# Kernel tuning notes

Measured on AMD Instinct MI355X. Metric: run time of the kernel, lower is better.

## Reference

```python
import jax, jax.numpy as jnp
from jax import lax

D_MODEL = 2048
BATCH = 1
SEQ = 8192
DEPTH = 4

N_A_LAYERS = DEPTH // 2
N_B_LAYERS = DEPTH - N_A_LAYERS
EPS = 1e-6
MOD_INIT = 0.1
N_MOD = 6

CHUNK = 128
SGU_WIDTH = 2 * D_MODEL
SGU_GROUPS = 16
SGU_GROUP_DIM = SGU_WIDTH // SGU_GROUPS

D_FF = 11 * D_MODEL // 4
CONV_W = 3

N_HEADS = 16
HEAD_DIM = D_MODEL // N_HEADS
N_KV = 4
GROUP = N_HEADS // N_KV
N_BRANCH = 3
N_KV_TENSORS = 2 * N_BRANCH
CMP_LEN = 32
CMP_STRIDE = 16
SLC_LEN = 64
SLC_TOPK = 16
N_FORCED_LOCAL = 2
WINDOW = 512
Q_BLOCK = 128
NEG_INF = -1e30
FORCE_BONUS = 1e4


def alibi_slopes():
    h = jnp.arange(1, N_HEADS + 1, dtype=jnp.float32)
    return (2.0 ** (-8.0 * h / N_HEADS)).reshape(N_KV, GROUP)


def rms_norm(x, gain):
    xf = x.astype(jnp.float32)
    y = xf * lax.rsqrt(jnp.mean(xf * xf, axis=-1, keepdims=True) + EPS)
    return (y * gain.astype(jnp.float32)).astype(x.dtype)


def adaln(c, w, b, n):
    m = jax.nn.silu(c) @ w + b
    return jnp.split(m[:, None, :], n, axis=-1)


def modulate(x, gain, shift, scale):
    return rms_norm(x, gain) * (1 + scale) + shift


def masked_softmax(s, valid):
    s = jnp.where(valid, s, NEG_INF)
    m = jnp.max(s, axis=-1, keepdims=True)
    e = jnp.where(valid, jnp.exp(s - m), 0.0)
    return e / jnp.maximum(jnp.sum(e, axis=-1, keepdims=True), 1e-30)


def conv_ffn(h, w_up, conv_w, conv_b, w_down):
    T = h.shape[1]
    z = h @ w_up
    zp = jnp.pad(z, ((0, 0), (CONV_W - 1, 0), (0, 0)))
    z = conv_b + sum(conv_w[k] * zp[:, k:k + T] for k in range(CONV_W))
    a, v = jnp.split(z, 2, axis=-1)
    return (jax.nn.silu(a) * v) @ w_down


def chunked_sgu(h, w_in, v_gain, w_s, b_s, w_out):
    B, T, _ = h.shape
    u, v = jnp.split(jax.nn.gelu(h @ w_in), 2, axis=-1)
    v = rms_norm(v, v_gain).reshape(B, T // CHUNK, CHUNK, SGU_GROUPS, SGU_GROUP_DIM)
    w_causal = jnp.where(jnp.tril(jnp.ones((CHUNK, CHUNK), dtype=bool)), w_s, 0.0)
    sv = jnp.einsum('gts,bnsgc->bntgc', w_causal, v) + b_s.T[:, :, None]
    return (u * sv.reshape(B, T, SGU_WIDTH)) @ w_out


def nsa_shared_kv(x, c, gain, mod_w, mod_b, w_kv, cmp_pos, cmp_w1, cmp_w2, k_gain):
    B, T, _ = x.shape
    shift, scale = adaln(c, mod_w, mod_b, 2)
    h = modulate(x, gain, shift, scale)
    kv = (h @ w_kv).reshape(B, T, N_KV_TENSORS, N_KV, HEAD_DIM)
    n_cmp = T // CMP_STRIDE - 1

    def compress(t, i):
        s = t.reshape(B, T // CMP_STRIDE, CMP_STRIDE, N_KV, HEAD_DIM)
        blocks = jnp.concatenate([s[:, :-1], s[:, 1:]], axis=2) + cmp_pos[i][:, None, :]
        flat = blocks.transpose(0, 1, 3, 2, 4).reshape(B, n_cmp, N_KV, CMP_LEN * HEAD_DIM)
        return jax.nn.gelu(flat @ cmp_w1[i]) @ cmp_w2[i]

    k_cmp = rms_norm(compress(kv[:, :, 0], 0), k_gain[0])
    v_cmp = compress(kv[:, :, 1], 1)
    k_slc = rms_norm(kv[:, :, 2], k_gain[1])
    v_slc = kv[:, :, 3]
    k_win = rms_norm(kv[:, :, 4], k_gain[2])
    v_win = kv[:, :, 5]
    return (k_cmp, v_cmp, k_slc, v_slc, k_win, v_win)


def nsa_attention(h, kv, w_in, q_gain, w_o):
    k_cmp, v_cmp, k_slc, v_slc, k_win, v_win = kv
    B, T, _ = h.shape
    f32 = jnp.float32
    proj = h @ w_in
    q = rms_norm(proj[..., :N_HEADS * HEAD_DIM].reshape(B, T, N_KV, GROUP, HEAD_DIM), q_gain)
    gates = jax.nn.sigmoid(proj[..., N_HEADS * HEAD_DIM:].astype(f32)).reshape(B, T, N_BRANCH, N_KV, GROUP)
    sl = alibi_slopes()[None, :, :, None, None]
    scale = HEAD_DIM ** -0.5
    n_cmp = k_cmp.shape[1]
    n_slc = T // SLC_LEN
    top_k = min(SLC_TOPK, n_slc)
    cmp_start = jnp.arange(n_cmp) * CMP_STRIDE
    cmp_end = cmp_start + CMP_LEN - 1
    blk = jnp.arange(n_slc)
    slc_start = blk * SLC_LEN
    overlap = ((cmp_start[:, None] < slc_start[None, :] + SLC_LEN)
               & (cmp_start[:, None] + CMP_LEN > slc_start[None, :])).astype(f32)
    k_blocks = k_slc.reshape(B, n_slc, SLC_LEN, N_KV, HEAD_DIM).transpose(0, 3, 1, 2, 4)
    v_blocks = v_slc.reshape(B, n_slc, SLC_LEN, N_KV, HEAD_DIM).transpose(0, 3, 1, 2, 4)
    k_win_p = jnp.pad(k_win, ((0, 0), (WINDOW, 0), (0, 0), (0, 0)))
    v_win_p = jnp.pad(v_win, ((0, 0), (WINDOW, 0), (0, 0), (0, 0)))
    b_ix = jnp.arange(B)[:, None, None, None]
    g_ix = jnp.arange(N_KV)[None, :, None, None]
    tok = jnp.arange(SLC_LEN)
    n_sel = top_k * SLC_LEN

    def query_block(qb):
        t0 = qb * Q_BLOCK
        qi = lax.dynamic_slice_in_dim(q, t0, Q_BLOCK, axis=1)
        gi = lax.dynamic_slice_in_dim(gates, t0, Q_BLOCK, axis=1)
        t = t0 + jnp.arange(Q_BLOCK)
        d_cmp = t[:, None] - cmp_end[None, :]
        s = jnp.einsum('bqgrd,bngd->bgrqn', qi, k_cmp, preferred_element_type=f32) * scale - sl * d_cmp
        p_cmp = masked_softmax(s, d_cmp >= 0)
        o_cmp = jnp.einsum('bgrqn,bngd->bqgrd', p_cmp, v_cmp.astype(f32))
        imp = jnp.einsum('bgrqn,ns->bgqs', p_cmp, overlap)
        cur = (t // SLC_LEN)[:, None]
        forced = (blk[None, :] == 0) | ((blk[None, :] <= cur) & (blk[None, :] > cur - N_FORCED_LOCAL))
        imp = jnp.where(forced, imp + FORCE_BONUS, imp)
        imp = jnp.where(blk[None, :] <= cur, imp, NEG_INF)
        _, idx = lax.top_k(imp, top_k)
        ks = k_blocks[b_ix, g_ix, idx].reshape(B, N_KV, Q_BLOCK, n_sel, HEAD_DIM)
        vs = v_blocks[b_ix, g_ix, idx].reshape(B, N_KV, Q_BLOCK, n_sel, HEAD_DIM)
        d_slc = (t[None, None, :, None, None] - (idx[..., None] * SLC_LEN + tok)).reshape(B, N_KV, 1, Q_BLOCK, n_sel)
        s = jnp.einsum('bqgrd,bgqkd->bgrqk', qi, ks, preferred_element_type=f32) * scale - sl * d_slc
        p = masked_softmax(s, d_slc >= 0)
        o_slc = jnp.einsum('bgrqk,bgqkd->bqgrd', p, vs.astype(f32))
        kw = lax.dynamic_slice_in_dim(k_win_p, t0, Q_BLOCK + WINDOW, axis=1)
        vw = lax.dynamic_slice_in_dim(v_win_p, t0, Q_BLOCK + WINDOW, axis=1)
        sp = t0 - WINDOW + jnp.arange(Q_BLOCK + WINDOW)
        d_win = t[:, None] - sp[None, :]
        valid = (d_win >= 0) & (d_win < WINDOW) & (sp[None, :] >= 0)
        s = jnp.einsum('bqgrd,bkgd->bgrqk', qi, kw, preferred_element_type=f32) * scale - sl * d_win
        p = masked_softmax(s, valid)
        o_win = jnp.einsum('bgrqk,bkgd->bqgrd', p, vw.astype(f32))
        g = gi[..., None]
        return g[:, :, 0] * o_cmp + g[:, :, 1] * o_slc + g[:, :, 2] * o_win

    out = lax.map(query_block, jnp.arange(T // Q_BLOCK))
    out = out.transpose(1, 0, 2, 3, 4, 5).reshape(B, T, N_HEADS * HEAD_DIM).astype(h.dtype)
    return out @ w_o


def setup_inputs(seed: int = 0) -> dict:
    key = jax.random.key(seed)
    ks = jax.random.split(key, 32)
    f32 = jnp.float32

    def dense(k, shape, fan_in, mult=1.0):
        return jax.random.normal(k, shape, f32) * (mult * fan_in ** -0.5)

    def near_one(k, shape):
        return 1.0 + 0.02 * jax.random.normal(k, shape, f32)

    def small(k, shape):
        return 0.02 * jax.random.normal(k, shape, f32)

    gate_offset = jnp.zeros((N_MOD, D_MODEL), f32).at[jnp.array([2, 5])].set(1.0).reshape(N_MOD * D_MODEL)
    return {
        'x': jax.random.normal(ks[0], (BATCH, SEQ, D_MODEL), f32),
        'c': jax.random.normal(ks[1], (BATCH, D_MODEL), f32),
        'mod_w': dense(ks[2], (DEPTH, D_MODEL, N_MOD * D_MODEL), D_MODEL, MOD_INIT),
        'mod_b': small(ks[3], (DEPTH, N_MOD * D_MODEL)) + gate_offset,
        'norm_gain': near_one(ks[4], (DEPTH, 2, D_MODEL)),
        'ffn_w_up': dense(ks[5], (DEPTH, D_MODEL, 2 * D_FF), D_MODEL),
        'ffn_conv_w': dense(ks[6], (DEPTH, CONV_W, 2 * D_FF), CONV_W),
        'ffn_conv_b': small(ks[7], (DEPTH, 2 * D_FF)),
        'ffn_w_down': dense(ks[8], (DEPTH, D_FF, D_MODEL), D_FF),
        'sgu_w_in': dense(ks[9], (N_A_LAYERS, D_MODEL, 2 * SGU_WIDTH), D_MODEL),
        'sgu_v_gain': near_one(ks[10], (N_A_LAYERS, SGU_WIDTH)),
        'sgu_w_s': dense(ks[11], (N_A_LAYERS, SGU_GROUPS, CHUNK, CHUNK), CHUNK),
        'sgu_b_s': near_one(ks[12], (N_A_LAYERS, SGU_GROUPS, CHUNK)),
        'sgu_w_out': dense(ks[13], (N_A_LAYERS, SGU_WIDTH, D_MODEL), SGU_WIDTH),
        'kv_gain': near_one(ks[14], (D_MODEL,)),
        'kv_mod_w': dense(ks[15], (D_MODEL, 2 * D_MODEL), D_MODEL, MOD_INIT),
        'kv_mod_b': small(ks[16], (2 * D_MODEL,)),
        'w_kv': dense(ks[17], (D_MODEL, N_KV_TENSORS * N_KV * HEAD_DIM), D_MODEL),
        'cmp_pos': 0.5 * jax.random.normal(ks[18], (2, CMP_LEN, HEAD_DIM), f32),
        'cmp_w1': dense(ks[19], (2, CMP_LEN * HEAD_DIM, HEAD_DIM), CMP_LEN * HEAD_DIM),
        'cmp_w2': dense(ks[20], (2, HEAD_DIM, HEAD_DIM), HEAD_DIM),
        'k_gain': near_one(ks[21], (N_BRANCH, HEAD_DIM)),
        'nsa_w_in': dense(ks[22], (N_B_LAYERS, D_MODEL, N_HEADS * HEAD_DIM + N_BRANCH * N_HEADS), D_MODEL),
        'nsa_q_gain': near_one(ks[23], (N_B_LAYERS, HEAD_DIM)),
        'nsa_w_o': dense(ks[24], (N_B_LAYERS, N_HEADS * HEAD_DIM, D_MODEL), N_HEADS * HEAD_DIM),
    }


def reference(x, c, mod_w, mod_b, norm_gain, ffn_w_up, ffn_conv_w, ffn_conv_b, ffn_w_down,
              sgu_w_in, sgu_v_gain, sgu_w_s, sgu_b_s, sgu_w_out,
              kv_gain, kv_mod_w, kv_mod_b, w_kv, cmp_pos, cmp_w1, cmp_w2, k_gain,
              nsa_w_in, nsa_q_gain, nsa_w_o):
    shared_kv = None
    for layer in range(DEPTH):
        if layer == N_A_LAYERS:
            shared_kv = nsa_shared_kv(x, c, kv_gain, kv_mod_w, kv_mod_b, w_kv, cmp_pos, cmp_w1, cmp_w2, k_gain)
        sh1, sc1, g1, sh2, sc2, g2 = adaln(c, mod_w[layer], mod_b[layer], N_MOD)
        h = modulate(x, norm_gain[layer, 0], sh1, sc1)
        if layer < N_A_LAYERS:
            a = layer
            y = chunked_sgu(h, sgu_w_in[a], sgu_v_gain[a], sgu_w_s[a], sgu_b_s[a], sgu_w_out[a])
        else:
            bl = layer - N_A_LAYERS
            y = nsa_attention(h, shared_kv, nsa_w_in[bl], nsa_q_gain[bl], nsa_w_o[bl])
        x = x + g1 * y
        h = modulate(x, norm_gain[layer, 1], sh2, sc2)
        x = x + g2 * conv_ffn(h, ffn_w_up[layer], ffn_conv_w[layer], ffn_conv_b[layer], ffn_w_down[layer])
    return x
```

## Files before the change

kernel.hip:

```cpp
#include <hip/hip_runtime.h>
#include <cstdio>
#include <cstdint>
namespace pg8 {
#define PG8_LAS __attribute__((address_space(3)))
typedef unsigned short bf16_t;
typedef short bf16x8 __attribute__((ext_vector_type(8)));
typedef float f32x4 __attribute__((ext_vector_type(4)));
typedef unsigned u32x4 __attribute__((ext_vector_type(4)));
constexpr int BM = 256, BK = 64, HALF = 128, HTB = HALF * BK * 2  , STAGE_BYTES = 8 * HTB, NXCD = 8, WGM = 8;

__host__ __device__ __forceinline__ int lds_byte(int r, int c) { const int st = (r >> 4) * 2 + (c >> 5), rr = r & 15, cc = c & 31, ob = rr * 64 + cc * 2; return st * 1024 + (ob ^ (((ob >> 9) & 1) << 5)); }
__host__ __device__ __forceinline__ void stage_rc(int b, int& R, int& C) { const int st = b / 1024, sb = b % 1024, swz = sb ^ (((sb >> 9) & 1) << 5); R = (st >> 1) * 16 + swz / 64; C = (st & 1) * 32 + (swz % 64) / 2; }
__host__ __device__ __forceinline__ int perm32(int rho) { const int n = rho >> 4, i = rho & 15; return 8 * (i >> 2) + 4 * n + (i & 3); }

struct Unit { int pm, pn; };
struct Gemm { const bf16_t* A; const bf16_t* Bt; int M, N, K; };

struct StaticOrder {
    int nM, nN, nwg, G, c;
    __host__ __device__ void init(int M, int N, int G_, int c_) { nM = M / BM; nN = N / BM; nwg = nM * nN; G = G_; c = c_; }
    __host__ __device__ bool next(int i, Unit& u) const {
        const long L = (long)i * G + c; if (L >= nwg) return false;
        int wgid = (int)L; { const int q = nwg / NXCD, r = nwg % NXCD, xcd = wgid % NXCD, off = wgid / NXCD; wgid = (xcd < r ? xcd * (q + 1) : r * (q + 1) + (xcd - r) * q) + off; }
        const int nig = WGM * nN, gid = wgid / nig, fm = gid * WGM, gsz = (nM - fm) < WGM ? (nM - fm) : WGM;
// ... 295 lines not shown
        if (old + 1u == (gen + 1u) * nloc) {
            __builtin_amdgcn_fence(__ATOMIC_RELEASE, "agent");
            asm volatile("s_waitcnt vmcnt(0)" ::: "memory");
            const unsigned og = xb_add(&bar[XB_TOP], 1u);
            const unsigned tg = og / nx;
            if (og + 1u == (tg + 1u) * nx) xb_add(&bar[XB_TOPGEN], 1u);
            else XB_SPIN(xb_ld(&bar[XB_TOPGEN]) == tg, bar);
            __builtin_amdgcn_fence(__ATOMIC_ACQUIRE, "agent");
            xb_add(&bar[XB_XGEN(b.x)], 1u);
            asm volatile("s_waitcnt vmcnt(0)" ::: "memory");
        } else {
            XB_SPIN(xb_ld(&bar[XB_XGEN(b.x)]) == gen, bar);
            __builtin_amdgcn_fence(__ATOMIC_ACQUIRE, "agent");
            asm volatile("s_waitcnt vmcnt(0)" ::: "memory");
        }
    }
    __syncthreads();
}

struct Frame {
    LAS unsigned char* lds;
    int tid, lane, wave;
    int vcu, G;
    unsigned char* ws;
};
__device__ __forceinline__ const float* in_ptr(const Frame& F, int i) {
    const volatile LAS unsigned* p = (const volatile LAS unsigned*)(F.lds + LDSCTL_OFF) + 2 * i;
    const unsigned lo = __builtin_amdgcn_readfirstlane(p[0]), hi = __builtin_amdgcn_readfirstlane(p[1]);
    return (const float*)(((unsigned long long)hi << 32) | lo);
}
__device__ __forceinline__ float wave_sum(float v) {
#pragma unroll
    for (int o = 1; o < 64; o <<= 1) v += __shfl_xor(v, o);
    return v;
}
__device__ __forceinline__ float wave_max(float v) {
#pragma unroll
    for (int o = 1; o < 64; o <<= 1) v = fmaxf(v, __shfl_xor(v, o));
    return v;
}

__device__ __forceinline__ void p0_transpose_item(const float* W, int ldw, int K, int N, bf16* WT, LAS float* scr, int item, int lane) {
    const int nblk = N / 32, kb = item / nblk, nb = item % nblk, k0 = 64 * kb, n0 = 32 * nb;
#pragma unroll 8
    for (int i = 0; i < 32; ++i) { const int kk = 2 * i + (lane >> 5); scr[kk * 33 + (lane & 31)] = W[(size_t)(k0 + kk) * ldw + n0 + (lane & 31)]; }
    LDS_WAIT(); asm volatile("" ::: "memory");
    const int c = lane & 7;
#pragma unroll
    for (int j = 0; j < 4; ++j) { const int n = (lane >> 3) + 8 * j; const LAS float* s = scr + (8 * c) * 33 + n;
        v4u o; o.x = pk2(s[0 * 33], s[1 * 33]); o.y = pk2(s[2 * 33], s[3 * 33]); o.z = pk2(s[4 * 33], s[5 * 33]); o.w = pk2(s[6 * 33], s[7 * 33]);
        *(GAS v4u*)(WT + (size_t)(n0 + n) * K + k0 + 8 * c) = o; }
    LDS_WAIT(); asm volatile("" ::: "memory");
}
__device__ __forceinline__ void p0_gemv_item(Frame& F, int it) {
    const float* W; const float* bias; float* out; int N; int col0;
    if (it < 192) { const int l = it / 48, cb = it % 48; W = in_ptr(F, 2) + (size_t)l * D * NMOD; N = NMOD; bias = in_ptr(F, 3) + l * NMOD; out = (float*)(F.ws + WS_MODS) + l * NMOD; col0 = cb * 256; }
    else { const int cb = it - 192; W = in_ptr(F, 15); N = 4096; bias = in_ptr(F, 16); out = (float*)(F.ws + WS_KVMOD); col0 = cb * 256; }
    const float* c = in_ptr(F, 1);
    f32x4 acc = (f32x4){0.f, 0.f, 0.f, 0.f};
    const float* wp = W + (size_t)(F.wave * 256) * N + col0 + 4 * F.lane;
#pragma unroll 8
    for (int k = 0; k < 256; ++k) { const float cv = c[F.wave * 256 + k]; const float s = silu_f(cv); const f32x4 w = *(const GAS f32x4*)(wp + (size_t)k * N); acc += s * w; }
    LAS float* red = (LAS float*)F.lds;
    *(LAS f32x4*)(red + F.wave * 256 + 4 * F.lane) = acc;
    __syncthreads();
    if (F.tid < 256) { float s = bias[col0 + F.tid];
#pragma unroll
        for (int w = 0; w < 8; ++w) s += red[w * 256 + F.tid];
        out[col0 + F.tid] = s; }
    __syncthreads();
}
__device__ __forceinline__ void p0_posb_item(Frame& F, int i) {
    const float* pos = in_ptr(F, 18) + i * 4096; const float* W1 = in_ptr(F, 19) + (size_t)i * 4096 * 128;
    float a0 = 0.f, a1 = 0.f;
    for (int k = F.wave * 512; k < F.wave * 512 + 512; ++k) { const float p = pos[k]; a0 += p * W1[k * 128 + F.lane]; a1 += p * W1[k * 128 + 64 + F.lane]; }
    LAS float* red = (LAS float*)F.lds;
    red[F.wave * 128 + F.lane] = a0; red[F.wave * 128 + 64 + F.lane] = a1;
    __syncthreads();
    if (F.tid < 128) { float s = 0.f;
#pragma unroll
        for (int w = 0; w < 8; ++w) s += red[w * 128 + F.tid];
        ((float*)(F.ws + WS_POSB))[i * 128 + F.tid] = s; }
    __syncthreads();
}
__device__ __forceinline__ void p0_prologue(Frame& F) {
    for (int it = F.vcu; it < 210; it += F.G) { if (it < 208) p0_gemv_item(F, it); else p0_posb_item(F, it - 208); }
    { const float* ws_ = in_ptr(F, 11); bf16* o = (bf16*)(F.ws + WS_WSB);
      for (int i = F.vcu * 512 + F.tid; i < 2 * 16 * 128 * 128; i += F.G * 512) { const int s = i & 127, t = (i >> 7) & 127; o[i] = (s <= t) ? (bf16)f2bf(ws_[i]) : (bf16)0; } }
    { const float* wi = in_ptr(F, 22); bf16* o = (bf16*)(F.ws + WS_WGT);
      for (int i = F.vcu * 512 + F.tid; i < 2 * 48 * D; i += F.G * 512) { const int k = i & (D - 1), c = (i >> 11) % 48, b = i / (48 * D); o[i] = (bf16)f2bf(wi[(size_t)b * D * NQG + (size_t)k * NQG + 2048 + c]); } }
    LAS float* scr = (LAS float*)(F.lds + RING_OFF + F.wave * 16384);
    const int gw = F.vcu * NWAVES + F.wave, NGW = F.G * NWAVES;
    constexpr int I_SGIN = (D / 64) * (2 * SGW / 32), I_SGOUT = (SGW / 64) * (D / 32), I_UP = (D / 64) * (DFF2 / 32), I_DOWN = (DFF / 64) * (D / 32);
    constexpr int I_KV = (D / 64) * (NKVC / 32), I_Q = (D / 64) * (D / 32), I_O = I_Q;
    constexpr int I_W1 = (4096 / 64) * (128 / 32), I_W2 = (128 / 64) * (128 / 32);
    constexpr int NITEMS = 2 * I_SGIN + 2 * I_SGOUT + 4 * I_UP + 4 * I_DOWN + I_KV + 2 * I_Q + 2 * I_O + 2 * I_W1 + 2 * I_W2;
    for (int it = gw; it < NITEMS; it += NGW) {
        int r = it;
        if (r < 2 * I_SGIN) { const int a = r / I_SGIN; r -= a * I_SGIN; p0_transpose_item(in_ptr(F, 9) + (size_t)a * D * 2 * SGW, 2 * SGW, D, 2 * SGW, (bf16*)(F.ws + WS_WT_SGIN) + (size_t)a * 2 * SGW * D, scr, r, F.lane); continue; } r -= 2 * I_SGIN;
        if (r < 2 * I_SGOUT) { const int a = r / I_SGOUT; r -= a * I_SGOUT; p0_transpose_item(in_ptr(F, 13) + (size_t)a * SGW * D, D, SGW, D, (bf16*)(F.ws + WS_WT_SGOUT) + (size_t)a * D * SGW, scr, r, F.lane); continue; } r -= 2 * I_SGOUT;
        if (r < 4 * I_UP) { const int a = r / I_UP; r -= a * I_UP; p0_transpose_item(in_ptr(F, 5) + (size_t)a * D * DFF2, DFF2, D, DFF2, (bf16*)(F.ws + WS_WT_UP) + (size_t)a * DFF2 * D, scr, r, F.lane); continue; } r -= 4 * I_UP;
        if (r < 4 * I_DOWN) { const int a = r / I_DOWN; r -= a * I_DOWN; p0_transpose_item(in_ptr(F, 8) + (size_t)a * DFF * D, D, DFF, D, (bf16*)(F.ws + WS_WT_DOWN) + (size_t)a * D * DFF, scr, r, F.lane); continue; } r -= 4 * I_DOWN;
        if (r < I_KV) { p0_transpose_item(in_ptr(F, 17), NKVC, D, NKVC, (bf16*)(F.ws + WS_WT_KV), scr, r, F.lane); continue; } r -= I_KV;
        if (r < 2 * I_Q) { const int a = r / I_Q; r -= a * I_Q; p0_transpose_item(in_ptr(F, 22) + (size_t)a * D * NQG, NQG, D, D, (bf16*)(F.ws + WS_WT_Q) + (size_t)a * D * D, scr, r, F.lane); continue; } r -= 2 * I_Q;
        if (r < 2 * I_O) { const int a = r / I_O; r -= a * I_O; p0_transpose_item(in_ptr(F, 24) + (size_t)a * D * D, D, D, D, (bf16*)(F.ws + WS_WT_O) + (size_t)a * D * D, scr, r, F.lane); continue; } r -= 2 * I_O;
        if (r < 2 * I_W1) { const int a = r / I_W1; r -= a * I_W1; p0_transpose_item(in_ptr(F, 19) + (size_t)a * 4096 * 128, 128, 4096, 128, (bf16*)(F.ws + WS_W1T) + (size_t)a * 128 * 4096, scr, r, F.lane); continue; } r -= 2 * I_W1;
        { const int a = r / I_W2; r -= a * I_W2; p0_transpose_item(in_ptr(F, 20) + (size_t)a * 128 * 128, 128, 128, 128, (bf16*)(F.ws + WS_W2T) + (size_t)a * 128 * 128, scr, r, F.lane); }
    }
}

template <bool DUAL>
__device__ __forceinline__ void rowmod_phase(Frame& F, const float* x, const float* gain, const float* shift, const float* scale, bf16* out,
                                             const float* gain2, const float* shift2, const float* scale2, bf16* out2) {
    const int gw = F.vcu * NWAVES + F.wave, NGW = F.G * NWAVES;
    f32x4 ca[8], cb[8], ca2[8], cb2[8];
#pragma unroll
    for (int j = 0; j < 8; ++j) { const int c = 4 * F.lane + 256 * j;
        const f32x4 g = *(const GAS f32x4*)(gain + c), sc = *(const GAS f32x4*)(scale + c); ca[j] = g * (sc + 1.0f); cb[j] = *(const GAS f32x4*)(shift + c);
        if (DUAL) { const f32x4 g2 = *(const GAS f32x4*)(gain2 + c), sc2 = *(const GAS f32x4*)(scale2 + c); ca2[j] = g2 * (sc2 + 1.0f); cb2[j] = *(const GAS f32x4*)(shift2 + c); } }
    for (int m = gw; m < T; m += NGW) {
        const GAS f32x4* xr = (const GAS f32x4*)(x + (size_t)m * D) + F.lane;
        f32x4 v[8]; float s = 0.f;
#pragma unroll
        for (int j = 0; j < 8; ++j) { v[j] = xr[64 * j]; s += (v[j].x * v[j].x + v[j].y * v[j].y) + (v[j].z * v[j].z + v[j].w * v[j].w); }
        const float rstd = 1.0f / sqrtf(wave_sum(s) * (1.0f / D) + EPS);
        GAS v2u* o8 = (GAS v2u*)(out + (size_t)m * D) + F.lane;
#pragma unroll
        for (int j = 0; j < 8; ++j) { const f32x4 y = v[j] * rstd * ca[j] + cb[j]; v2u w; w.x = pk2(y.x, y.y); w.y = pk2(y.z, y.w); o8[64 * j] = w; }
        if (DUAL) { GAS v2u* p8 = (GAS v2u*)(out2 + (size_t)m * D) + F.lane;
#pragma unroll
            for (int j = 0; j < 8; ++j) { const f32x4 y = v[j] * rstd * ca2[j] + cb2[j]; v2u w; w.x = pk2(y.x, y.y); w.y = pk2(y.z, y.w); p8[64 * j] = w; } }
    }
}

__device__ __forceinline__ void colss_phase(Frame& F) {
    const bf16* VT = (const bf16*)(F.ws + WS_VT); float* SSP = (float*)(F.ws + WS_SSP);
    LAS float* red = (LAS float*)F.lds;
    for (int it = F.vcu; it < 512; it += F.G) {
        const int tb = it >> 5, cb = it & 31; const int t0 = tb * 512 + 8 * F.lane;
        float a[8];
#pragma unroll
        for (int e = 0; e < 8; ++e) a[e] = 0.f;
#pragma unroll 4
        for (int i = 0; i < 16; ++i) { const v4u v = *(const GAS v4u*)(VT + (size_t)(cb * 128 + F.wave * 16 + i) * T + t0);
            const unsigned w[4] = {v.x, v.y, v.z, v.w};
#pragma unroll
            for (int q = 0; q < 4; ++q) { const float lo = bflo(w[q]), hi = bfhi(w[q]); a[2 * q] += lo * lo; a[2 * q + 1] += hi * hi; } }
#pragma unroll
        for (int e = 0; e < 8; ++e) red[F.wave * 512 + 8 * F.lane + e] = a[e];
        __syncthreads();
        { float s = 0.f;
#pragma unroll
          for (int w = 0; w < 8; ++w) s += red[w * 512 + F.tid];
          SSP[(size_t)cb * T + tb * 512 + F.tid] = s; }
        __syncthreads();
    }
}
__device__ __forceinline__ void spatial_phase(Frame& F, int a) {
    const bf16* Wc = (const bf16*)(F.ws + WS_WSB) + (size_t)a * 16 * 128 * 128; const float* vgain = in_ptr(F, 10) + a * SGW; const float* bs = in_ptr(F, 12) + a * 16 * 128;
    const bf16* VT = (const bf16*)(F.ws + WS_VT); const bf16* U = (const bf16*)(F.ws + WS_U); bf16* US = (bf16*)(F.ws + WS_US); const float* SSP = (const float*)(F.ws + WS_SSP);
    LAS float* rsl = (LAS float*)F.lds;
    const int wr = F.wave >> 2, wc = F.wave & 3, fr = F.lane & 15, fq = F.lane >> 4;
    for (int unit = F.vcu; unit < 64 * 16; unit += F.G) {
        const int n = unit >> 4, g = unit & 15;
        __syncthreads();
        if (F.tid < 128) { float ss = 0.f;
#pragma unroll 8
            for (int cb = 0; cb < 32; ++cb) ss += SSP[(size_t)cb * T + n * 128 + F.tid];
            rsl[F.tid] = 1.0f / sqrtf(ss * (1.0f / SGW) + EPS); }
        __syncthreads();
        f32x4 acc[4][4];
#pragma unroll
        for (int mi = 0; mi < 4; ++mi)
#pragma unroll
            for (int ni = 0; ni < 4; ++ni) acc[mi][ni] = (f32x4){0.f, 0.f, 0.f, 0.f};
#pragma unroll
        for (int ks = 0; ks < 4; ++ks) {
            if (ks * 32 > wr * 64 + 63) continue;
            float rs[8];
#pragma unroll
            for (int j = 0; j < 8; ++j) rs[j] = rsl[ks * 32 + 8 * fq + j];
            bf16x8 af[4], bfr[4];
#pragma unroll
            for (int mi = 0; mi < 4; ++mi) { const v4u w = *(const GAS v4u*)(Wc + ((size_t)(g * 128 + wr * 64 + mi * 16 + fr) * 128 + ks * 32 + 8 * fq));
                v4u o; o.x = pk2(bflo(w.x) * rs[0], bfhi(w.x) * rs[1]); o.y = pk2(bflo(w.y) * rs[2], bfhi(w.y) * rs[3]); o.z = pk2(bflo(w.z) * rs[4], bfhi(w.z) * rs[5]); o.w = pk2(bflo(w.w) * rs[6], bfhi(w.w) * rs[7]);
                af[mi] = __builtin_bit_cast(bf16x8, o); }
#pragma unroll
            for (int ni = 0; ni < 4; ++ni) bfr[ni] = *(const GAS bf16x8*)(VT + (size_t)(g * 256 + wc * 64 + ni * 16 + fr) * T + n * 128 + ks * 32 + 8 * fq);
#pragma unroll
            for (int mi = 0; mi < 4; ++mi)
#pragma unroll
                for (int ni = 0; ni < 4; ++ni) acc[mi][ni] = __builtin_amdgcn_mfma_f32_16x16x32_bf16(bfr[ni], af[mi], acc[mi][ni], 0, 0, 0);
        }
#pragma unroll
        for (int mi = 0; mi < 4; ++mi) { const int t = wr * 64 + mi * 16 + fr; const float bt = bs[g * 128 + t]; const size_t ro = (size_t)(n * 128 + t) * SGW;
#pragma unroll
            for (int ni = 0; ni < 4; ++ni) { const int cc = g * 256 + wc * 64 + ni * 16 + 4 * fq;
                const v2u uu = *(const GAS v2u*)(U + ro + cc); const f32x4 gv = *(const GAS f32x4*)(vgain + cc); const f32x4 val = acc[mi][ni] * gv + bt;
                v2u o; o.x = pk2(bflo(uu.x) * val.x, bfhi(uu.x) * val.y); o.y = pk2(bflo(uu.y) * val.z, bfhi(uu.y) * val.w);
                *(GAS v2u*)(US + ro + cc) = o; } }
    }
}

__device__ __forceinline__ void convgate_phase(Frame& F, int layer) {
    const bf16* Z = (const bf16*)(F.ws + WS_Z); bf16* Gb = (bf16*)(F.ws + WS_G);
    const float* cw = in_ptr(F, 6) + (size_t)layer * 3 * DFF2; const float* cbv = in_ptr(F, 7) + (size_t)layer * DFF2;
    const int gw = F.vcu * NWAVES + F.wave, NGW = F.G * NWAVES;
    for (int it = gw; it < 11 * 256; it += NGW) {
        const int cc = it % 11, rc = it / 11; const int j0 = cc * 512 + 8 * F.lane, t0 = rc * 32;
        float wa[3][8], wv[3][8], ba[8], bv[8];
#pragma unroll
        for (int k = 0; k < 3; ++k)
#pragma unroll
            for (int e = 0; e < 8; ++e) { wa[k][e] = cw[k * DFF2 + j0 + e]; wv[k][e] = cw[k * DFF2 + DFF + j0 + e]; }
#pragma unroll
        for (int e = 0; e < 8; ++e) { ba[e] = cbv[j0 + e]; bv[e] = cbv[DFF + j0 + e]; }
        float a1[8], a2[8], v1[8], v2[8];
#pragma unroll
        for (int e = 0; e < 8; ++e) { a1[e] = 0.f; a2[e] = 0.f; v1[e] = 0.f; v2[e] = 0.f; }
        if (t0 > 0) {
            const v4u pa1 = *(const GAS v4u*)(Z + (size_t)(t0 - 1) * DFF2 + j0), pa2 = *(const GAS v4u*)(Z + (size_t)(t0 - 2) * DFF2 + j0);
            const v4u pv1 = *(const GAS v4u*)(Z + (size_t)(t0 - 1) * DFF2 + DFF + j0), pv2 = *(const GAS v4u*)(Z + (size_t)(t0 - 2) * DFF2 + DFF + j0);
            const unsigned xa1[4] = {pa1.x, pa1.y, pa1.z, pa1.w}, xa2[4] = {pa2.x, pa2.y, pa2.z, pa2.w}, xv1[4] = {pv1.x, pv1.y, pv1.z, pv1.w}, xv2[4] = {pv2.x, pv2.y, pv2.z, pv2.w};
#pragma unroll
            for (int q = 0; q < 4; ++q) { a1[2 * q] = bflo(xa1[q]); a1[2 * q + 1] = bfhi(xa1[q]); a2[2 * q] = bflo(xa2[q]); a2[2 * q + 1] = bfhi(xa2[q]);
                v1[2 * q] = bflo(xv1[q]); v1[2 * q + 1] = bfhi(xv1[q]); v2[2 * q] = bflo(xv2[q]); v2[2 * q + 1] = bfhi(xv2[q]); }
        }
#pragma unroll 2
        for (int t = t0; t < t0 + 32; ++t) {
            const v4u pa = *(const GAS v4u*)(Z + (size_t)t * DFF2 + j0), pv = *(const GAS v4u*)(Z + (size_t)t * DFF2 + DFF + j0);
            const unsigned xa[4] = {pa.x, pa.y, pa.z, pa.w}, xv[4] = {pv.x, pv.y, pv.z, pv.w};
            float a0[8], v0[8], o[8];
#pragma unroll
            for (int q = 0; q < 4; ++q) { a0[2 * q] = bflo(xa[q]); a0[2 * q + 1] = bfhi(xa[q]); v0[2 * q] = bflo(xv[q]); v0[2 * q + 1] = bfhi(xv[q]); }
#pragma unroll
            for (int e = 0; e < 8; ++e) { const float av = ba[e] + wa[0][e] * a2[e] + wa[1][e] * a1[e] + wa[2][e] * a0[e]; const float vv = bv[e] + wv[0][e] * v2[e] + wv[1][e] * v1[e] + wv[2][e] * v0[e];
                o[e] = silu_f(av) * vv; a2[e] = a1[e]; a1[e] = a0[e]; v2[e] = v1[e]; v1[e] = v0[e]; }
            v4u w; w.x = pk2(o[0], o[1]); w.y = pk2(o[2], o[3]); w.z = pk2(o[4], o[5]); w.w = pk2(o[6], o[7]);
            *(GAS v4u*)(Gb + (size_t)t * DFF + j0) = w;
        }
    }
}

constexpr int CP_RED = 0, CP_H1 = 65536, CP_SSP = CP_H1 + 16 * 136 * 2, CP_END = CP_SSP + 8 * 16 * 4;
static_assert(CP_END <= RING_BYTES, "compress LDS");
__device__ __forceinline__ void kvpost_phase(Frame& F) {
    bf16* KV = (bf16*)(F.ws + WS_KV); const float* kg = in_ptr(F, 21);
    const int gw = F.vcu * NWAVES + F.wave, NGW = F.G * NWAVES;
    const int lane = F.lane, fr = lane & 15, fq = lane >> 4, w = F.wave;
    for (int t = gw; t < T; t += NGW) {
#pragma unroll
        for (int q = 0; q < 2; ++q) { const int tensor = q ? 4 : 2; bf16* p = KV + (size_t)t * NKVC + tensor * 512 + 8 * lane;
            const v4u v = *(const GAS v4u*)p; const unsigned wv[4] = {v.x, v.y, v.z, v.w}; float x[8]; float ss = 0.f;
#pragma unroll
            for (int e = 0; e < 4; ++e) { x[2 * e] = bflo(wv[e]); x[2 * e + 1] = bfhi(wv[e]); ss += x[2 * e] * x[2 * e] + x[2 * e + 1] * x[2 * e + 1]; }
            ss += __shfl_xor(ss, 1); ss += __shfl_xor(ss, 2); ss += __shfl_xor(ss, 4); ss += __shfl_xor(ss, 8);
            const float rs = 1.0f / sqrtf(ss * (1.0f / HD) + EPS); const float* gp = kg + (q ? 2 : 1) * HD + ((8 * lane) & 127);
            v4u o; o.x = pk2(x[0] * rs * gp[0], x[1] * rs * gp[1]); o.y = pk2(x[2] * rs * gp[2], x[3] * rs * gp[3]); o.z = pk2(x[4] * rs * gp[4], x[5] * rs * gp[5]); o.w = pk2(x[6] * rs * gp[6], x[7] * rs * gp[7]);
            *(GAS v4u*)p = o; }
    }
    const float* posb = (const float*)(F.ws + WS_POSB);
    LAS f32x4* red = (LAS f32x4*)(F.lds + CP_RED); LAS bf16* h1 = (LAS bf16*)(F.lds + CP_H1); LAS float* ssp = (LAS float*)(F.lds + CP_SSP);
    for (int it = F.vcu; it < 256; it += F.G) {
        const int i = it >> 7, g = (it >> 5) & 3, n0 = (it & 31) * 16;
        const bf16* W1T = (const bf16*)(F.ws + WS_W1T) + (size_t)i * 128 * 4096; const bf16* W2T = (const bf16*)(F.ws + WS_W2T) + (size_t)i * 128 * 128;
        int nrow = n0 + fr; if (nrow > NCMP - 1) nrow = NCMP - 1;
        f32x4 acc[8];
#pragma unroll
        for (int ni = 0; ni < 8; ++ni) acc[ni] = (f32x4){0.f, 0.f, 0.f, 0.f};
#pragma unroll 2
        for (int ks = 0; ks < 16; ++ks) { const int l = 4 * w + (ks >> 2), d0 = (ks & 3) * 32;
            const bf16x8 a = *(const GAS bf16x8*)(KV + (size_t)(16 * nrow + l) * NKVC + i * 512 + g * 128 + d0 + 8 * fq);
            bf16x8 b[8];
#pragma unroll
            for (int ni = 0; ni < 8; ++ni) b[ni] = *(const GAS bf16x8*)(W1T + (size_t)(ni * 16 + fr) * 4096 + (16 * w + ks) * 32 + 8 * fq);
#pragma unroll
            for (int ni = 0; ni < 8; ++ni) acc[ni] = __builtin_amdgcn_mfma_f32_16x16x32_bf16(a, b[ni], acc[ni], 0, 0, 0); }
#pragma unroll
        for (int ni = 0; ni < 8; ++ni) red[(w * 8 + ni) * 64 + lane] = acc[ni];
        __syncthreads();
        { const int e = F.tid, ni = e >> 6, l2 = e & 63; f32x4 v = red[ni * 64 + l2];
#pragma unroll
          for (int ww = 1; ww < 8; ++ww) v += red[(ww * 8 + ni) * 64 + l2];
          const int col = ni * 16 + (l2 & 15); const float pb = posb[i * 128 + col];
#pragma unroll
          for (int q = 0; q < 4; ++q) h1[(4 * (l2 >> 4) + q) * 136 + col] = (bf16)f2bf(pg8::gelu_tanh(v[q] + pb)); }
        __syncthreads();
        f32x4 acc2 = (f32x4){0.f, 0.f, 0.f, 0.f};
#pragma unroll
        for (int k2 = 0; k2 < 4; ++k2) { const bf16x8 a = *(const LAS bf16x8*)(h1 + fr * 136 + k2 * 32 + 8 * fq); const bf16x8 b = *(const GAS bf16x8*)(W2T + (size_t)(16 * w + fr) * 128 + k2 * 32 + 8 * fq);
            acc2 = __builtin_amdgcn_mfma_f32_16x16x32_bf16(a, b, acc2, 0, 0, 0); }
        if (i == 0) {
            float sq[4];
// ... 463 lines not shown
}

struct Args { const float* in[25]; float* out; unsigned char* ws; int ph_lo, ph_hi; };
constexpr int NPHASES = 37;
__global__ void __launch_bounds__(NWAVES * 64, 2) yoco_fwd(Args args) {
    extern __shared__ __attribute__((aligned(16))) unsigned char lds[];
    Frame F;
    F.lds = (LAS unsigned char*)lds;
    F.tid = threadIdx.x; F.lane = F.tid & 63; F.wave = __builtin_amdgcn_readfirstlane(F.tid >> 6);
    F.G = gridDim.x; { const int bx = blockIdx.x; F.vcu = (F.G % 8 == 0) ? (bx % 8) * (F.G / 8) + bx / 8 : bx; }
    F.ws = args.ws;
    for (int u = F.tid; u < (LDS_BYTES - LDSCTL_OFF) / 4; u += NWAVES * 64) ((LAS unsigned*)(F.lds + LDSCTL_OFF))[u] = 0u;
    __syncthreads();
    if (F.tid < 27) { const unsigned long long pv = F.tid < 25 ? (unsigned long long)args.in[F.tid] : (F.tid == 25 ? (unsigned long long)args.out : (unsigned long long)args.ws);
        volatile LAS unsigned* p = (volatile LAS unsigned*)(F.lds + LDSCTL_OFF) + 2 * F.tid; p[0] = (unsigned)pv; p[1] = (unsigned)(pv >> 32); }
    __syncthreads();
#if MK_ONE_LAUNCH
    constexpr int lo = 0, hi = NPHASES;
#else
    const int lo = args.ph_lo, hi = args.ph_hi;
#endif
    if (hi - lo > 1) { XcdBarrier b0 = xcd_barrier_post((unsigned*)((gu32*)args.ws + CW_BAR), (volatile LAS unsigned*)(F.lds + MISC_OFF) + 8); (void)b0; }
    int pc = 0;
#define PH_BEGIN if (lo <= pc && pc < hi) { unsigned char* ws = (unsigned char*)in_ptr(F, 26); F.ws = ws; \
    { int t_ = threadIdx.x; asm volatile("" : "+v"(t_)); F.tid = t_; F.lane = t_ & 63; F.wave = __builtin_amdgcn_readfirstlane(t_ >> 6); }
#define PH_END } { const bool both_ = (lo <= pc && pc + 1 < hi); ++pc; if (both_) { XcdBarrier bar; bar.bar = (unsigned*)((gu32*)in_ptr(F, 26) + CW_BAR); bar.x = xb_xcc_id(); bar.st = (volatile LAS unsigned*)(F.lds + MISC_OFF) + 8; xcd_barrier(bar); } }
#define P_HB ((bf16*)(ws + WS_H))
#define P_HKV ((bf16*)(ws + WS_HKV))
#define P_XA ((float*)(ws + WS_XA))
#define P_XB ((float*)(ws + WS_XB))
#define P_MODS ((const float*)(ws + WS_MODS) + (size_t)layer * NMOD)
#define P_NG (in_ptr(F, 4) + (size_t)layer * 2 * D)
#define P_XIN (layer == 0 ? in_ptr(F, 0) : (const float*)P_XB)
#define P_XOUT (layer == DEPTH - 1 ? (float*)in_ptr(F, 25) : P_XB)
#define P_RING (F.lds + RING_OFF)
#ifndef REP_P0
#define REP_P0 1
#endif
#ifndef REP_ATTN
#define REP_ATTN 1
#endif
#ifndef REP_GEMM
#define REP_GEMM 1
#endif
#ifndef REP_MISC
#define REP_MISC 1
#endif
#if REP_GEMM == 2
#define GEMM_CALL(EPI, g, S, E) do { pg8::gemm_phase<EPI, pg8::StaticOrder, PG8_ALIGN, PG8_SP2>(P_RING, g, S, E, F.tid); pg8::gemm_phase<EPI, pg8::StaticOrder, PG8_ALIGN, PG8_SP2>(P_RING, g, S, E, F.tid); } while (0)
#else
#define GEMM_CALL(EPI, g, S, E) pg8::gemm_phase<EPI, pg8::StaticOrder, PG8_ALIGN, PG8_SP2>(P_RING, g, S, E, F.tid)
#endif

    PH_BEGIN for (int rep_ = 0; rep_ < REP_P0; ++rep_) { p0_prologue(F); __syncthreads(); } PH_END

    for (int layer = 0; layer < DEPTH; ++layer) {
        PH_BEGIN
            const float* mods = P_MODS;
            if (layer == NA) { const float* kvm = (const float*)(ws + WS_KVMOD); rowmod_phase<true>(F, P_XIN, P_NG, mods, mods + D, P_HB, in_ptr(F, 14), kvm, kvm + D, P_HKV); }
            else rowmod_phase<false>(F, P_XIN, P_NG, mods, mods + D, P_HB, nullptr, nullptr, nullptr, nullptr);
        PH_END
        if (layer < NA) {
            PH_BEGIN
                const bf16* Wt = (const bf16*)(ws + WS_WT_SGIN) + (size_t)layer * 2 * SGW * D;
                { pg8::Gemm g{P_HB, Wt, T, SGW, D}; pg8::StaticOrder S; S.init(T, SGW, F.G, (int)blockIdx.x); pg8::EpiBf16<1> E{(bf16*)(ws + WS_U), SGW};
                  GEMM_CALL(pg8::EpiBf16<1>, g, S, E); }
                { pg8::Gemm g{Wt + (size_t)SGW * D, P_HB, SGW, T, D}; pg8::StaticOrder S; S.init(SGW, T, F.G, (int)blockIdx.x); pg8::EpiBf16<1> E{(bf16*)(ws + WS_VT), T};
                  GEMM_CALL(pg8::EpiBf16<1>, g, S, E); }
            PH_END
            PH_BEGIN for (int rep_ = 0; rep_ < REP_MISC; ++rep_) colss_phase(F); PH_END
            PH_BEGIN for (int rep_ = 0; rep_ < REP_MISC; ++rep_) spatial_phase(F, layer); PH_END
            PH_BEGIN
                { pg8::Gemm g{(const bf16*)(ws + WS_US), (const bf16*)(ws + WS_WT_SGOUT) + (size_t)layer * D * SGW, T, D, SGW}; pg8::StaticOrder S; S.init(T, D, F.G, (int)blockIdx.x);
                  pg8::EpiResid E{P_XIN, P_XA, D, P_MODS + 2 * D};
                  GEMM_CALL(pg8::EpiResid, g, S, E); }
            PH_END
        } else {
            if (layer == NA) {
                PH_BEGIN
                    { pg8::Gemm g{P_HKV, (const bf16*)(ws + WS_WT_KV), T, NKVC, D}; pg8::StaticOrder S; S.init(T, NKVC, F.G, (int)blockIdx.x); pg8::EpiBf16<0> E{(bf16*)(ws + WS_KV), NKVC};
                      GEMM_CALL(pg8::EpiBf16<0>, g, S, E); }
                PH_END
                PH_BEGIN kvpost_phase(F); PH_END
            }
            PH_BEGIN
                { pg8::Gemm g{P_HB, (const bf16*)(ws + WS_WT_Q) + (size_t)(layer - NA) * D * D, T, D, D}; pg8::StaticOrder S; S.init(T, D, F.G, (int)blockIdx.x); pg8::EpiBf16<0> E{(bf16*)(ws + WS_Q), D};
                  GEMM_CALL(pg8::EpiBf16<0>, g, S, E); }
                for (int rep_ = 0; rep_ < REP_MISC; ++rep_) gates_phase(F, layer - NA);
            PH_END
            PH_BEGIN for (int rep_ = 0; rep_ < REP_ATTN; ++rep_) attn_phase(F, layer - NA); PH_END
            PH_BEGIN
                { pg8::Gemm g{(const bf16*)(ws + WS_ATT), (const bf16*)(ws + WS_WT_O) + (size_t)(layer - NA) * D * D, T, D, D}; pg8::StaticOrder S; S.init(T, D, F.G, (int)blockIdx.x);
                  pg8::EpiResid E{P_XIN, P_XA, D, P_MODS + 2 * D};
                  GEMM_CALL(pg8::EpiResid, g, S, E); }
            PH_END
        }
        PH_BEGIN { const float* mods = P_MODS; rowmod_phase<false>(F, P_XA, P_NG + D, mods + 3 * D, mods + 4 * D, P_HB, nullptr, nullptr, nullptr, nullptr); } PH_END
        PH_BEGIN
            { pg8::Gemm g{P_HB, (const bf16*)(ws + WS_WT_UP) + (size_t)layer * DFF2 * D, T, DFF2, D}; pg8::StaticOrder S; S.init(T, DFF2, F.G, (int)blockIdx.x); pg8::EpiBf16<0> E{(bf16*)(ws + WS_Z), DFF2};
              GEMM_CALL(pg8::EpiBf16<0>, g, S, E); }
        PH_END
        PH_BEGIN for (int rep_ = 0; rep_ < REP_MISC; ++rep_) convgate_phase(F, layer); PH_END
        PH_BEGIN
            { pg8::Gemm g{(const bf16*)(ws + WS_G), (const bf16*)(ws + WS_WT_DOWN) + (size_t)layer * D * DFF, T, D, DFF}; pg8::StaticOrder S; S.init(T, D, F.G, (int)blockIdx.x);
              pg8::EpiResid E{P_XA, P_XOUT, D, P_MODS + 5 * D};
              GEMM_CALL(pg8::EpiResid, g, S, E); }
        PH_END
// ... 32 lines not shown
```

Measured before the change: 5.338 ms.

## Use LDS transpose reads and atomic work queue for weight prologue; coarsen conv-gate

```diff
diff --git a/kernel.hip b/kernel.hip
--- a/kernel.hip
+++ b/kernel.hip
@@ -371,6 +371,29 @@
         *(GAS v4u*)(WT + (size_t)(n0 + n) * K + k0 + 8 * c) = o; }
     LDS_WAIT(); asm volatile("" ::: "memory");
 }
+__device__ __forceinline__ void p0_tr_item(const float* W, int ldw, int K, int N, bf16* WT, LAS unsigned char* tile, int item, int lane) {
+    typedef short s16x4_ __attribute__((ext_vector_type(4)));
+    const int nblk = N / 64, kb = item / nblk, nb = item - kb * nblk, k0 = 64 * kb, n0 = 64 * nb;
+    const int lk = lane >> 4, n4 = (lane & 15) * 4;
+    f32x4 v[16];
+#pragma unroll
+    for (int j = 0; j < 16; ++j) v[j] = *(const GAS f32x4*)(W + (size_t)(k0 + 4 * j + lk) * ldw + n0 + n4);
+#pragma unroll
+    for (int j = 0; j < 16; ++j) { v2u w; w.x = pk2(v[j].x, v[j].y); w.y = pk2(v[j].z, v[j].w); *(LAS v2u*)(tile + (4 * j + lk) * 136 + n4 * 2) = w; }
+    LDS_WAIT(); asm volatile("" ::: "memory");
+    const int jg = lane >> 4, i = lane & 15, q = i >> 2, p = i & 3;
+    const int tb = (int)(unsigned)(size_t)tile;
+#pragma unroll
+    for (int r = 0; r < 8; ++r) { const int nb16 = r & 3, kc = 4 * (r >> 2) + jg;
+        const int addr = tb + (8 * kc + q) * 136 + (16 * nb16 + 4 * p) * 2;
+        s16x4_ lo, hi;
+        asm volatile("ds_read_b64_tr_b16 %0, %1" : "=&v"(lo) : "v"(addr) : "memory");
+        asm volatile("ds_read_b64_tr_b16 %0, %1 offset:544" : "=&v"(hi) : "v"(addr) : "memory");
+        asm volatile("s_waitcnt lgkmcnt(0)" ::: "memory"); __builtin_amdgcn_sched_barrier(0);
+        const v2u a = __builtin_bit_cast(v2u, lo), b = __builtin_bit_cast(v2u, hi);
+        *(GAS v4u*)(WT + (size_t)(n0 + 16 * nb16 + i) * K + k0 + 8 * kc) = (v4u){a.x, a.y, b.x, b.y}; }
+    LDS_WAIT(); asm volatile("" ::: "memory");
+}
 __device__ __forceinline__ void p0_gemv_item(Frame& F, int it) {
     const float* W; const float* bias; float* out; int N; int col0;
     if (it < 192) { const int l = it / 48, cb = it % 48; W = in_ptr(F, 2) + (size_t)l * D * NMOD; N = NMOD; bias = in_ptr(F, 3) + l * NMOD; out = (float*)(F.ws + WS_MODS) + l * NMOD; col0 = cb * 256; }
@@ -402,29 +425,35 @@
         ((float*)(F.ws + WS_POSB))[i * 128 + F.tid] = s; }
     __syncthreads();
 }
-__device__ __forceinline__ void p0_prologue(Frame& F) {
-    for (int it = F.vcu; it < 210; it += F.G) { if (it < 208) p0_gemv_item(F, it); else p0_posb_item(F, it - 208); }
+__device__ __forceinline__ void p0_prologue(Frame& F, int rep = 0) {
+    for (int it = (int)blockIdx.x; it < 210; it += F.G) { if (it < 208) p0_gemv_item(F, it); else p0_posb_item(F, it - 208); }
     { const float* ws_ = in_ptr(F, 11); bf16* o = (bf16*)(F.ws + WS_WSB);
       for (int i = F.vcu * 512 + F.tid; i < 2 * 16 * 128 * 128; i += F.G * 512) { const int s = i & 127, t = (i >> 7) & 127; o[i] = (s <= t) ? (bf16)f2bf(ws_[i]) : (bf16)0; } }
     { const float* wi = in_ptr(F, 22); bf16* o = (bf16*)(F.ws + WS_WGT);
       for (int i = F.vcu * 512 + F.tid; i < 2 * 48 * D; i += F.G * 512) { const int k = i & (D - 1), c = (i >> 11) % 48, b = i / (48 * D); o[i] = (bf16)f2bf(wi[(size_t)b * D * NQG + (size_t)k * NQG + 2048 + c]); } }
-    LAS float* scr = (LAS float*)(F.lds + RING_OFF + F.wave * 16384);
-    const int gw = F.vcu * NWAVES + F.wave, NGW = F.G * NWAVES;
-    constexpr int I_SGIN = (D / 64) * (2 * SGW / 32), I_SGOUT = (SGW / 64) * (D / 32), I_UP = (D / 64) * (DFF2 / 32), I_DOWN = (DFF / 64) * (D / 32);
-    constexpr int I_KV = (D / 64) * (NKVC / 32), I_Q = (D / 64) * (D / 32), I_O = I_Q;
-    constexpr int I_W1 = (4096 / 64) * (128 / 32), I_W2 = (128 / 64) * (128 / 32);
+    LAS unsigned char* tile = F.lds + RING_OFF + F.wave * 16384;
+    constexpr int I_SGIN = (D / 64) * (2 * SGW / 64), I_SGOUT = (SGW / 64) * (D / 64), I_UP = (D / 64) * (DFF2 / 64), I_DOWN = (DFF / 64) * (D / 64);
+    constexpr int I_KV = (D / 64) * (NKVC / 64), I_Q = (D / 64) * (D / 64), I_O = I_Q, I_W1 = (4096 / 64) * (128 / 64), I_W2 = (128 / 64) * (128 / 64);
     constexpr int NITEMS = 2 * I_SGIN + 2 * I_SGOUT + 4 * I_UP + 4 * I_DOWN + I_KV + 2 * I_Q + 2 * I_O + 2 * I_W1 + 2 * I_W2;
-    for (int it = gw; it < NITEMS; it += NGW) {
+    const int gq = (int)(blockIdx.x & 7);
+    gu32* qctr = (gu32*)(F.ws + WS_CTL) + 2048 + 64 * gq + 512 * rep;
+    int tk = 0; if (F.lane == 0) tk = (int)__hip_atomic_fetch_add(qctr, 1u, RLX_AGENT); tk = __builtin_amdgcn_readfirstlane(tk);
+    int sub = 0, nxk = 0;
+    for (;;) {
+        const int it = (tk * 8 + gq) * 2 + sub;
+        if (it >= NITEMS) break;
+        int nx = 0; if (sub == 0) { if (F.lane == 0) nx = (int)__hip_atomic_fetch_add(qctr, 1u, RLX_AGENT); }
         int r = it;
-        if (r < 2 * I_SGIN) { const int a = r / I_SGIN; r -= a * I_SGIN; p0_transpose_item(in_ptr(F, 9) + (size_t)a * D * 2 * SGW, 2 * SGW, D, 2 * SGW, (bf16*)(F.ws + WS_WT_SGIN) + (size_t)a * 2 * SGW * D, scr, r, F.lane); continue; } r -= 2 * I_SGIN;
-        if (r < 2 * I_SGOUT) { const int a = r / I_SGOUT; r -= a * I_SGOUT; p0_transpose_item(in_ptr(F, 13) + (size_t)a * SGW * D, D, SGW, D, (bf16*)(F.ws + WS_WT_SGOUT) + (size_t)a * D * SGW, scr, r, F.lane); continue; } r -= 2 * I_SGOUT;
-        if (r < 4 * I_UP) { const int a = r / I_UP; r -= a * I_UP; p0_transpose_item(in_ptr(F, 5) + (size_t)a * D * DFF2, DFF2, D, DFF2, (bf16*)(F.ws + WS_WT_UP) + (size_t)a * DFF2 * D, scr, r, F.lane); continue; } r -= 4 * I_UP;
-        if (r < 4 * I_DOWN) { const int a = r / I_DOWN; r -= a * I_DOWN; p0_transpose_item(in_ptr(F, 8) + (size_t)a * DFF * D, D, DFF, D, (bf16*)(F.ws + WS_WT_DOWN) + (size_t)a * D * DFF, scr, r, F.lane); continue; } r -= 4 * I_DOWN;
-        if (r < I_KV) { p0_transpose_item(in_ptr(F, 17), NKVC, D, NKVC, (bf16*)(F.ws + WS_WT_KV), scr, r, F.lane); continue; } r -= I_KV;
-        if (r < 2 * I_Q) { const int a = r / I_Q; r -= a * I_Q; p0_transpose_item(in_ptr(F, 22) + (size_t)a * D * NQG, NQG, D, D, (bf16*)(F.ws + WS_WT_Q) + (size_t)a * D * D, scr, r, F.lane); continue; } r -= 2 * I_Q;
-        if (r < 2 * I_O) { const int a = r / I_O; r -= a * I_O; p0_transpose_item(in_ptr(F, 24) + (size_t)a * D * D, D, D, D, (bf16*)(F.ws + WS_WT_O) + (size_t)a * D * D, scr, r, F.lane); continue; } r -= 2 * I_O;
-        if (r < 2 * I_W1) { const int a = r / I_W1; r -= a * I_W1; p0_transpose_item(in_ptr(F, 19) + (size_t)a * 4096 * 128, 128, 4096, 128, (bf16*)(F.ws + WS_W1T) + (size_t)a * 128 * 4096, scr, r, F.lane); continue; } r -= 2 * I_W1;
-        { const int a = r / I_W2; r -= a * I_W2; p0_transpose_item(in_ptr(F, 20) + (size_t)a * 128 * 128, 128, 128, 128, (bf16*)(F.ws + WS_W2T) + (size_t)a * 128 * 128, scr, r, F.lane); }
+        if (r < 2 * I_SGIN) { const int a = r / I_SGIN; r -= a * I_SGIN; p0_tr_item(in_ptr(F, 9) + (size_t)a * D * 2 * SGW, 2 * SGW, D, 2 * SGW, (bf16*)(F.ws + WS_WT_SGIN) + (size_t)a * 2 * SGW * D, tile, r, F.lane); }
+        else if ((r -= 2 * I_SGIN) < 2 * I_SGOUT) { const int a = r / I_SGOUT; r -= a * I_SGOUT; p0_tr_item(in_ptr(F, 13) + (size_t)a * SGW * D, D, SGW, D, (bf16*)(F.ws + WS_WT_SGOUT) + (size_t)a * D * SGW, tile, r, F.lane); }
+        else if ((r -= 2 * I_SGOUT) < 4 * I_UP) { const int a = r / I_UP; r -= a * I_UP; p0_tr_item(in_ptr(F, 5) + (size_t)a * D * DFF2, DFF2, D, DFF2, (bf16*)(F.ws + WS_WT_UP) + (size_t)a * DFF2 * D, tile, r, F.lane); }
+        else if ((r -= 4 * I_UP) < 4 * I_DOWN) { const int a = r / I_DOWN; r -= a * I_DOWN; p0_tr_item(in_ptr(F, 8) + (size_t)a * DFF * D, D, DFF, D, (bf16*)(F.ws + WS_WT_DOWN) + (size_t)a * D * DFF, tile, r, F.lane); }
+        else if ((r -= 4 * I_DOWN) < I_KV) { p0_tr_item(in_ptr(F, 17), NKVC, D, NKVC, (bf16*)(F.ws + WS_WT_KV), tile, r, F.lane); }
+        else if ((r -= I_KV) < 2 * I_Q) { const int a = r / I_Q; r -= a * I_Q; p0_tr_item(in_ptr(F, 22) + (size_t)a * D * NQG, NQG, D, D, (bf16*)(F.ws + WS_WT_Q) + (size_t)a * D * D, tile, r, F.lane); }
+        else if ((r -= 2 * I_Q) < 2 * I_O) { const int a = r / I_O; r -= a * I_O; p0_tr_item(in_ptr(F, 24) + (size_t)a * D * D, D, D, D, (bf16*)(F.ws + WS_WT_O) + (size_t)a * D * D, tile, r, F.lane); }
+        else if ((r -= 2 * I_O) < 2 * I_W1) { const int a = r / I_W1; r -= a * I_W1; p0_tr_item(in_ptr(F, 19) + (size_t)a * 4096 * 128, 128, 4096, 128, (bf16*)(F.ws + WS_W1T) + (size_t)a * 128 * 4096, tile, r, F.lane); }
+        else { r -= 2 * I_W1; const int a = r / I_W2; r -= a * I_W2; p0_tr_item(in_ptr(F, 20) + (size_t)a * 128 * 128, 128, 128, 128, (bf16*)(F.ws + WS_W2T) + (size_t)a * 128 * 128, tile, r, F.lane); }
+        if (sub == 0) { sub = 1; nxk = nx; } else { sub = 0; tk = __builtin_amdgcn_readfirstlane(nxk); }
     }
 }
 
@@ -521,43 +550,43 @@
     }
 }
 
+__device__ __forceinline__ void unpack8(const v4u p, float (&x)[8]) { x[0] = bflo(p.x); x[1] = bfhi(p.x); x[2] = bflo(p.y); x[3] = bfhi(p.y); x[4] = bflo(p.z); x[5] = bfhi(p.z); x[6] = bflo(p.w); x[7] = bfhi(p.w); }
 __device__ __forceinline__ void convgate_phase(Frame& F, int layer) {
     const bf16* Z = (const bf16*)(F.ws + WS_Z); bf16* Gb = (bf16*)(F.ws + WS_G);
     const float* cw = in_ptr(F, 6) + (size_t)layer * 3 * DFF2; const float* cbv = in_ptr(F, 7) + (size_t)layer * DFF2;
     const int gw = F.vcu * NWAVES + F.wave, NGW = F.G * NWAVES;
-    for (int it = gw; it < 11 * 256; it += NGW) {
-        const int cc = it % 11, rc = it / 11; const int j0 = cc * 512 + 8 * F.lane, t0 = rc * 32;
+    const int total = 11 * T, per = (total + NGW - 1) / NGW;
+    int L = gw * per; int Lend = L + per; if (Lend > total) Lend = total;
+    while (L < Lend) {
+        const int cc = L >> 13, tb = L & (T - 1); int n = Lend - L; if (n > T - tb) n = T - tb;
+        const int j0 = cc * 512 + 8 * F.lane;
         float wa[3][8], wv[3][8], ba[8], bv[8];
 #pragma unroll
-        for (int k = 0; k < 3; ++k)
-#pragma unroll
-            for (int e = 0; e < 8; ++e) { wa[k][e] = cw[k * DFF2 + j0 + e]; wv[k][e] = cw[k * DFF2 + DFF + j0 + e]; }
-#pragma unroll
-        for (int e = 0; e < 8; ++e) { ba[e] = cbv[j0 + e]; bv[e] = cbv[DFF + j0 + e]; }
+        for (int k = 0; k < 3; ++k) { const f32x4 a0 = *(const GAS f32x4*)(cw + k * DFF2 + j0), a1 = *(const GAS f32x4*)(cw + k * DFF2 + j0 + 4), v0 = *(const GAS f32x4*)(cw + k * DFF2 + DFF + j0), v1 = *(const GAS f32x4*)(cw + k * DFF2 + DFF + j0 + 4);
+#pragma unroll
+            for (int e = 0; e < 4; ++e) { wa[k][e] = a0[e]; wa[k][4 + e] = a1[e]; wv[k][e] = v0[e]; wv[k][4 + e] = v1[e]; } }
+        { const f32x4 a0 = *(const GAS f32x4*)(cbv + j0), a1 = *(const GAS f32x4*)(cbv + j0 + 4), v0 = *(const GAS f32x4*)(cbv + DFF + j0), v1 = *(const GAS f32x4*)(cbv + DFF + j0 + 4);
+#pragma unroll
+          for (int e = 0; e < 4; ++e) { ba[e] = a0[e]; ba[4 + e] = a1[e]; bv[e] = v0[e]; bv[4 + e] = v1[e]; } }
         float a1[8], a2[8], v1[8], v2[8];
 #pragma unroll
         for (int e = 0; e < 8; ++e) { a1[e] = 0.f; a2[e] = 0.f; v1[e] = 0.f; v2[e] = 0.f; }
-        if (t0 > 0) {
-            const v4u pa1 = *(const GAS v4u*)(Z + (size_t)(t0 - 1) * DFF2 + j0), pa2 = *(const GAS v4u*)(Z + (size_t)(t0 - 2) * DFF2 + j0);
-            const v4u pv1 = *(const GAS v4u*)(Z + (size_t)(t0 - 1) * DFF2 + DFF + j0), pv2 = *(const GAS v4u*)(Z + (size_t)(t0 - 2) * DFF2 + DFF + j0);
-            const unsigned xa1[4] = {pa1.x, pa1.y, pa1.z, pa1.w}, xa2[4] = {pa2.x, pa2.y, pa2.z, pa2.w}, xv1[4] = {pv1.x, pv1.y, pv1.z, pv1.w}, xv2[4] = {pv2.x, pv2.y, pv2.z, pv2.w};
-#pragma unroll
-            for (int q = 0; q < 4; ++q) { a1[2 * q] = bflo(xa1[q]); a1[2 * q + 1] = bfhi(xa1[q]); a2[2 * q] = bflo(xa2[q]); a2[2 * q + 1] = bfhi(xa2[q]);
-                v1[2 * q] = bflo(xv1[q]); v1[2 * q + 1] = bfhi(xv1[q]); v2[2 * q] = bflo(xv2[q]); v2[2 * q + 1] = bfhi(xv2[q]); }
-        }
-#pragma unroll 2
-        for (int t = t0; t < t0 + 32; ++t) {
-            const v4u pa = *(const GAS v4u*)(Z + (size_t)t * DFF2 + j0), pv = *(const GAS v4u*)(Z + (size_t)t * DFF2 + DFF + j0);
-            const unsigned xa[4] = {pa.x, pa.y, pa.z, pa.w}, xv[4] = {pv.x, pv.y, pv.z, pv.w};
-            float a0[8], v0[8], o[8];
-#pragma unroll
-            for (int q = 0; q < 4; ++q) { a0[2 * q] = bflo(xa[q]); a0[2 * q + 1] = bfhi(xa[q]); v0[2 * q] = bflo(xv[q]); v0[2 * q + 1] = bfhi(xv[q]); }
-#pragma unroll
-            for (int e = 0; e < 8; ++e) { const float av = ba[e] + wa[0][e] * a2[e] + wa[1][e] * a1[e] + wa[2][e] * a0[e]; const float vv = bv[e] + wv[0][e] * v2[e] + wv[1][e] * v1[e] + wv[2][e] * v0[e];
-                o[e] = silu_f(av) * vv; a2[e] = a1[e]; a1[e] = a0[e]; v2[e] = v1[e]; v1[e] = v0[e]; }
-            v4u w; w.x = pk2(o[0], o[1]); w.y = pk2(o[2], o[3]); w.z = pk2(o[4], o[5]); w.w = pk2(o[6], o[7]);
-            *(GAS v4u*)(Gb + (size_t)t * DFF + j0) = w;
-        }
+        if (tb >= 1) { unpack8(*(const GAS v4u*)(Z + (size_t)(tb - 1) * DFF2 + j0), a1); unpack8(*(const GAS v4u*)(Z + (size_t)(tb - 1) * DFF2 + DFF + j0), v1); }
+        if (tb >= 2) { unpack8(*(const GAS v4u*)(Z + (size_t)(tb - 2) * DFF2 + j0), a2); unpack8(*(const GAS v4u*)(Z + (size_t)(tb - 2) * DFF2 + DFF + j0), v2); }
+        int t = tb; const int te = tb + n;
+#define CG_ROW(pa, pv, tt) do { float a0[8], v0[8], o[8]; unpack8(pa, a0); unpack8(pv, v0); \
+            _Pragma("unroll") for (int e = 0; e < 8; ++e) { const float av = ba[e] + wa[0][e] * a2[e] + wa[1][e] * a1[e] + wa[2][e] * a0[e]; const float vv = bv[e] + wv[0][e] * v2[e] + wv[1][e] * v1[e] + wv[2][e] * v0[e]; \
+                o[e] = silu_f(av) * vv; a2[e] = a1[e]; a1[e] = a0[e]; v2[e] = v1[e]; v1[e] = v0[e]; } \
+            v4u w; w.x = pk2(o[0], o[1]); w.y = pk2(o[2], o[3]); w.z = pk2(o[4], o[5]); w.w = pk2(o[6], o[7]); *(GAS v4u*)(Gb + (size_t)(tt) * DFF + j0) = w; } while (0)
+        for (; t + 4 <= te; t += 4) {
+            const bf16* zp = Z + (size_t)t * DFF2 + j0;
+            const v4u pa0 = *(const GAS v4u*)(zp), pv0 = *(const GAS v4u*)(zp + DFF), pa1 = *(const GAS v4u*)(zp + DFF2), pv1 = *(const GAS v4u*)(zp + DFF2 + DFF);
+            const v4u pa2 = *(const GAS v4u*)(zp + 2 * DFF2), pv2 = *(const GAS v4u*)(zp + 2 * DFF2 + DFF), pa3 = *(const GAS v4u*)(zp + 3 * DFF2), pv3 = *(const GAS v4u*)(zp + 3 * DFF2 + DFF);
+            CG_ROW(pa0, pv0, t); CG_ROW(pa1, pv1, t + 1); CG_ROW(pa2, pv2, t + 2); CG_ROW(pa3, pv3, t + 3);
+        }
+        for (; t < te; ++t) { const bf16* zp = Z + (size_t)t * DFF2 + j0; const v4u pa0 = *(const GAS v4u*)(zp), pv0 = *(const GAS v4u*)(zp + DFF); CG_ROW(pa0, pv0, t); }
+#undef CG_ROW
+        L += n;
     }
 }
 
@@ -1127,7 +1156,7 @@
 #define GEMM_CALL(EPI, g, S, E) pg8::gemm_phase<EPI, pg8::StaticOrder, PG8_ALIGN, PG8_SP2>(P_RING, g, S, E, F.tid)
 #endif
 
-    PH_BEGIN for (int rep_ = 0; rep_ < REP_P0; ++rep_) { p0_prologue(F); __syncthreads(); } PH_END
+    PH_BEGIN for (int rep_ = 0; rep_ < REP_P0; ++rep_) { p0_prologue(F, rep_); __syncthreads(); } PH_END
 
     for (int layer = 0; layer < DEPTH; ++layer) {
         PH_BEGIN
```

After: 4.785 ms. -10.3%, faster.
